# Optimization experiments

Measured on AMD Instinct MI355X. Metric: run time of the kernel, lower is better.

## Reference

```python
import math
import jax, jax.numpy as jnp
from jax import lax
import numpy as np

D_MODEL = 1024
BATCH = 8
SEQ = 2048
DEPTH = 4

N_MIXERS = 4
HEAD_DIM = 64
ROPE_THETA = 500000.0
ROT_DIM = HEAD_DIM // 4
NEG_INF = -1e30
RMS_EPS = 1e-6
Q_BLOCK = 128

DIL_PAIRS = ((128, 1), (512, 4), (2048, 16))
A_HEADS_PER_GROUP = 5
A_HEADS = A_HEADS_PER_GROUP * len(DIL_PAIRS)
BAND_BLOCK = 64

B_HEADS = 16
B_Q_RANK = 256
B_KV_RANK = 128
B_NOPE = 64
B_ROPE = 32
B_V = 64

C_HEADS = 16
GRID_W = 64
NA_ROWS = 8
NA_COLS = 16

D_HEADS = 8
D_HEAD = 64

MLP_HIDDEN = 4 * D_MODEL
PLE_DIM = 256


def rmsnorm(x, g):
    xf = x.astype(jnp.float32)
    y = xf * lax.rsqrt(jnp.mean(xf * xf, axis=-1, keepdims=True) + RMS_EPS)
    return (y * g.astype(jnp.float32)).astype(x.dtype)


def rope_tables(seq_len, rot_dim):
    inv = ROPE_THETA ** (-jnp.arange(0, rot_dim, 2, dtype=jnp.float32) / rot_dim)
    ang = jnp.arange(seq_len, dtype=jnp.float32)[:, None] * inv[None, :]
    return jnp.cos(ang), jnp.sin(ang)


def apply_rope(x, cos, sin):
    r = cos.shape[-1]
    c = cos.astype(x.dtype)
    s = sin.astype(x.dtype)
    x1, x2, rest = x[..., :r], x[..., r:2 * r], x[..., 2 * r:]
    return jnp.concatenate([x1 * c - x2 * s, x2 * c + x1 * s, rest], axis=-1)


def banded_attention(q, k, v, half):
    Z, L, dh = q.shape
    qb = math.gcd(L, BAND_BLOCK)
    nb = L // qb
    kw = qb + 2 * half
    kp = jnp.pad(k, ((0, 0), (half, half), (0, 0)))
    vp = jnp.pad(v, ((0, 0), (half, half), (0, 0)))
    idx = np.arange(nb)[:, None] * qb + np.arange(kw)[None, :]
    kb = kp[:, idx]
    vb = vp[:, idx]
    rel = np.arange(kw)[None, :] - half - np.arange(qb)[:, None]
    kpos = idx - half
    valid = (np.abs(rel) <= half)[None] & ((kpos >= 0) & (kpos < L))[:, None, :]
    s = jnp.einsum('znqd,znkd->znqk', q.reshape(Z, nb, qb, dh), kb).astype(jnp.float32) * (dh ** -0.5)
    s = jnp.where(valid, s, NEG_INF)
    m = jnp.max(s, axis=-1, keepdims=True)
    e = jnp.exp(s - m)
    l = jnp.sum(e, axis=-1, keepdims=True)
    o = jnp.einsum('znqk,znkd->znqd', (e / l).astype(v.dtype), vb)
    lse = (m + jnp.log(l))[..., 0]
    return o.reshape(Z, L, dh), lse.reshape(Z, L)


def dense_block_attention(q, k, v, scale):
    B, H, S, dq = q.shape
    nb = S // Q_BLOCK
    qb = q.reshape(B, H, nb, Q_BLOCK, dq).transpose(2, 0, 1, 3, 4)

    def one(qi):
        s = jnp.einsum('bhqd,bhkd->bhqk', qi, k).astype(jnp.float32) * scale
        pr = jax.nn.softmax(s, axis=-1)
        return jnp.einsum('bhqk,bhkd->bhqd', pr.astype(v.dtype), v)

    o = lax.map(one, qb)
    return o.transpose(1, 2, 0, 3, 4).reshape(B, H, S, v.shape[-1])


def diff_block_attention(q1, q2, k1, k2, v, lam, scale):
    B, H, S, d = q1.shape
    nb = S // Q_BLOCK
    blk = lambda t: t.reshape(B, H, nb, Q_BLOCK, d).transpose(2, 0, 1, 3, 4)

    def one(qs):
        a, b = qs
        p1 = jax.nn.softmax(jnp.einsum('bhqd,bhkd->bhqk', a, k1).astype(jnp.float32) * scale, axis=-1)
        p2 = jax.nn.softmax(jnp.einsum('bhqd,bhkd->bhqk', b, k2).astype(jnp.float32) * scale, axis=-1)
        return jnp.einsum('bhqk,bhkd->bhqd', (p1 - lam * p2).astype(v.dtype), v)

    o = lax.map(one, (blk(q1), blk(q2)))
    return o.transpose(1, 2, 0, 3, 4).reshape(B, H, S, v.shape[-1])


def neighborhood_attention(q, k, v, rpb):
    B, H, S, dh = q.shape
    rows = S // GRID_W
    kh = min(NA_ROWS, rows)
    cb = NA_COLS
    kcw = 2 * NA_COLS
    ncb = GRID_W // cb
    starts = np.clip(np.arange(ncb) * cb - NA_COLS // 2, 0, GRID_W - kcw)
    key_cols = starts[:, None] + np.arange(kcw)[None, :]
    q_cols = np.arange(GRID_W).reshape(ncb, cb)
    win0 = np.clip(q_cols - NA_COLS // 2, 0, GRID_W - NA_COLS)[..., None]
    kc = key_cols[:, None, :]
    col_mask = (kc >= win0) & (kc < win0 + NA_COLS)
    col_off = np.clip(kc - q_cols[..., None] + NA_COLS - 1, 0, 2 * NA_COLS - 2)
    rpb_cols = rpb[:, :, col_off]
    grid = lambda t: t.reshape(B, H, rows, GRID_W, dh).transpose(2, 0, 1, 3, 4)
    qg, kg, vg = grid(q), grid(k), grid(v)
    scale = dh ** -0.5

    def one_row(r):
        rs = jnp.clip(r - kh // 2, 0, rows - kh)
        q_r = lax.dynamic_index_in_dim(qg, r, 0, keepdims=False).reshape(B, H, ncb, cb, dh)
        k_r = lax.dynamic_slice_in_dim(kg, rs, kh, 0)[:, :, :, key_cols]
        v_r = lax.dynamic_slice_in_dim(vg, rs, kh, 0)[:, :, :, key_cols]
        s = jnp.einsum('bhnqd,rbhnkd->bhnqrk', q_r, k_r).astype(jnp.float32) * scale
        row_off = rs + jnp.arange(kh) - r + NA_ROWS - 1
        bias = rpb_cols[:, row_off].astype(jnp.float32).transpose(0, 2, 3, 1, 4)
        s = jnp.where(col_mask[:, :, None, :], s + bias[None], NEG_INF)
        pr = jax.nn.softmax(s.reshape(B, H, ncb, cb, kh * kcw), axis=-1).reshape(s.shape)
        o = jnp.einsum('bhnqrk,rbhnkd->bhnqd', pr.astype(v.dtype), v_r)
        return o.reshape(B, H, GRID_W, dh)

    o = lax.map(one_row, jnp.arange(rows))
    return o.transpose(1, 2, 0, 3, 4).reshape(B, H, S, dh)


def _by_stride(t, dil):
    B, G, S, dh = t.shape
    return t.reshape(B, G, S // dil, dil, dh).transpose(0, 1, 3, 2, 4).reshape(B * G * dil, S // dil, dh)


def dilated_window_mixer(h, w_qkv, w_o, cos, sin):
    B, S, _ = h.shape
    G = A_HEADS_PER_GROUP
    qkv = (h @ w_qkv).reshape(B, S, 3, A_HEADS, HEAD_DIM).transpose(2, 0, 3, 1, 4)
    q = apply_rope(qkv[0], cos, sin)
    k = apply_rope(qkv[1], cos, sin)
    v = qkv[2]
    outs, lses = [], []
    for g, (window, dil) in enumerate(DIL_PAIRS):
        sl = slice(g * G, (g + 1) * G)
        half = window // (2 * dil)
        o, lse = banded_attention(_by_stride(q[:, sl], dil), _by_stride(k[:, sl], dil),
                                  _by_stride(v[:, sl], dil), half)
        outs.append(o.reshape(B, G, dil, S // dil, HEAD_DIM).transpose(0, 1, 3, 2, 4).reshape(B, G, S, HEAD_DIM))
        lses.append(lse.reshape(B, G, dil, S // dil).transpose(0, 1, 3, 2).reshape(B, G, S))
    alpha = jax.nn.softmax(jnp.stack(lses, axis=0), axis=0)
    o = jnp.concatenate([outs[g] * alpha[g][..., None].astype(h.dtype) for g in range(len(DIL_PAIRS))], axis=1)
    return o.transpose(0, 2, 1, 3).reshape(B, S, A_HEADS * HEAD_DIM) @ w_o


def latent_attention_mixer(h, w_in, q_norm, w_uq, kv_norm, w_ukv, w_o, cos, sin):
    B, S, _ = h.shape
    z = h @ w_in
    c_q = z[..., :B_Q_RANK]
    c_kv = z[..., B_Q_RANK:B_Q_RANK + B_KV_RANK]
    k_rope = z[..., B_Q_RANK + B_KV_RANK:]
    q = (rmsnorm(c_q, q_norm) @ w_uq).reshape(B, S, B_HEADS, B_NOPE + B_ROPE).transpose(0, 2, 1, 3)
    kv = (rmsnorm(c_kv, kv_norm) @ w_ukv).reshape(B, S, B_HEADS, B_NOPE + B_V).transpose(0, 2, 1, 3)
    q = jnp.concatenate([q[..., :B_NOPE], apply_rope(q[..., B_NOPE:], cos, sin)], axis=-1)
    k_rope = jnp.broadcast_to(apply_rope(k_rope, cos, sin)[:, None], (B, B_HEADS, S, B_ROPE))
    k = jnp.concatenate([kv[..., :B_NOPE], k_rope], axis=-1)
    v = kv[..., B_NOPE:]
    o = dense_block_attention(q, k, v, (B_NOPE + B_ROPE) ** -0.5)
    return o.transpose(0, 2, 1, 3).reshape(B, S, B_HEADS * B_V) @ w_o


def neighborhood_mixer(h, w_qkv, rpb, w_o):
    B, S, _ = h.shape
    qkv = (h @ w_qkv).reshape(B, S, 3, C_HEADS, HEAD_DIM).transpose(2, 0, 3, 1, 4)
    o = neighborhood_attention(qkv[0], qkv[1], qkv[2], rpb)
    return o.transpose(0, 2, 1, 3).reshape(B, S, C_HEADS * HEAD_DIM) @ w_o


def differential_mixer(h, w_qkv, lq1, lk1, lq2, lk2, subln, w_o, cos, sin, lambda_init):
    B, S, _ = h.shape
    q, k, v = jnp.split(h @ w_qkv, 3, axis=-1)
    q = apply_rope(q.reshape(B, S, 2 * D_HEADS, D_HEAD).transpose(0, 2, 1, 3), cos, sin).reshape(B, D_HEADS, 2, S, D_HEAD)
    k = apply_rope(k.reshape(B, S, 2 * D_HEADS, D_HEAD).transpose(0, 2, 1, 3), cos, sin).reshape(B, D_HEADS, 2, S, D_HEAD)
    v = v.reshape(B, S, D_HEADS, 2 * D_HEAD).transpose(0, 2, 1, 3)
    f32 = jnp.float32
    lam = (jnp.exp(jnp.sum(lq1.astype(f32) * lk1.astype(f32)))
           - jnp.exp(jnp.sum(lq2.astype(f32) * lk2.astype(f32))) + lambda_init)
    o = diff_block_attention(q[:, :, 0], q[:, :, 1], k[:, :, 0], k[:, :, 1], v, lam, D_HEAD ** -0.5)
    o = rmsnorm(o, subln) * (1.0 - lambda_init)
    return o.transpose(0, 2, 1, 3).reshape(B, S, 2 * D_HEADS * D_HEAD) @ w_o


def sq_relu_mlp(h, w_up, w_down):
    return jnp.square(jax.nn.relu(h @ w_up)) @ w_down


def setup_inputs(seed: int = 0) -> dict:
    key = jax.random.key(seed)
    keys = iter(jax.random.split(key, 40))

    def nrm(shape, scale):
        return jax.random.normal(next(keys), shape, jnp.float32) * scale

    def gain(shape):
        return 1.0 + nrm(shape, 0.02)

    nA, nB, nC, nD = (len(range(m, DEPTH, N_MIXERS)) for m in range(N_MIXERS))
    D = D_MODEL
    return {
        "x": nrm((BATCH, SEQ, D), 1.0),
        "p": nrm((DEPTH, BATCH, SEQ, PLE_DIM), 1.0),
        "a_norm": gain((nA, D)),
        "a_w_qkv": nrm((nA, D, 3 * A_HEADS * HEAD_DIM), D ** -0.5),
        "a_w_o": nrm((nA, A_HEADS * HEAD_DIM, D), (A_HEADS * HEAD_DIM) ** -0.5),
        "b_norm": gain((nB, D)),
        "b_w_in": nrm((nB, D, B_Q_RANK + B_KV_RANK + B_ROPE), D ** -0.5),
        "b_q_norm": gain((nB, B_Q_RANK)),
        "b_w_uq": nrm((nB, B_Q_RANK, B_HEADS * (B_NOPE + B_ROPE)), B_Q_RANK ** -0.5),
        "b_kv_norm": gain((nB, B_KV_RANK)),
        "b_w_ukv": nrm((nB, B_KV_RANK, B_HEADS * (B_NOPE + B_V)), B_KV_RANK ** -0.5),
        "b_w_o": nrm((nB, B_HEADS * B_V, D), (B_HEADS * B_V) ** -0.5),
        "c_norm": gain((nC, D)),
        "c_w_qkv": nrm((nC, D, 3 * C_HEADS * HEAD_DIM), D ** -0.5),
        "c_rpb": nrm((nC, C_HEADS, 2 * NA_ROWS - 1, 2 * NA_COLS - 1), 0.02),
        "c_w_o": nrm((nC, C_HEADS * HEAD_DIM, D), (C_HEADS * HEAD_DIM) ** -0.5),
        "d_norm": gain((nD, D)),
        "d_w_qkv": nrm((nD, D, 3 * 2 * D_HEADS * D_HEAD), D ** -0.5),
        "d_lambda_q1": nrm((nD, D_HEAD), 0.1),
        "d_lambda_k1": nrm((nD, D_HEAD), 0.1),
        "d_lambda_q2": nrm((nD, D_HEAD), 0.1),
        "d_lambda_k2": nrm((nD, D_HEAD), 0.1),
        "d_subln": gain((nD, 2 * D_HEAD)),
        "d_w_o": nrm((nD, 2 * D_HEADS * D_HEAD, D), (2 * D_HEADS * D_HEAD) ** -0.5),
        "mlp_norm": gain((DEPTH, D)),
        "w_up": nrm((DEPTH, D, MLP_HIDDEN), D ** -0.5),
        "w_down": nrm((DEPTH, MLP_HIDDEN, D), MLP_HIDDEN ** -0.5),
# ... rest of the reference not shown
```

## Files before the change

kernel.hip:

```cpp
#include <hip/hip_runtime.h>
#include <hip/hip_cooperative_groups.h>
#include <cstdio>
#include <cstdint>
namespace cg = cooperative_groups;

namespace pg8 {
#define PG8_LAS __attribute__((address_space(3)))
typedef unsigned short bf16_t;
typedef short bf16x8 __attribute__((ext_vector_type(8)));
typedef float f32x4 __attribute__((ext_vector_type(4)));
typedef unsigned u32x4 __attribute__((ext_vector_type(4)));
constexpr int BM = 256, BK = 64, HALF = 128, HTB = HALF * BK * 2  , STAGE_BYTES = 8 * HTB, NXCD = 8, WGM = 8;

__host__ __device__ __forceinline__ int lds_byte(int r, int c) { const int st = (r >> 4) * 2 + (c >> 5), rr = r & 15, cc = c & 31, ob = rr * 64 + cc * 2; return st * 1024 + (ob ^ (((ob >> 9) & 1) << 5)); }
__host__ __device__ __forceinline__ void stage_rc(int b, int& R, int& C) { const int st = b / 1024, sb = b % 1024, swz = sb ^ (((sb >> 9) & 1) << 5); R = (st >> 1) * 16 + swz / 64; C = (st & 1) * 32 + (swz % 64) / 2; }
__host__ __device__ __forceinline__ int perm32(int rho) { const int n = rho >> 4, i = rho & 15; return 8 * (i >> 2) + 4 * n + (i & 3); }

struct Unit { int pm, pn; };
struct Gemm { const bf16_t* A; const bf16_t* Bt; int M, N, K; };

struct StaticOrder {
    int nM, nN, nwg, G, c;
    __host__ __device__ void init(int M, int N, int G_, int c_) { nM = M / BM; nN = N / BM; nwg = nM * nN; G = G_; c = c_; }
    __host__ __device__ bool next(int i, Unit& u) const {
// ... 252 lines not shown
    }
    __syncthreads();
}

enum { EPI_QK = 0, EPI_VT, EPI_RESID, EPI_SQRELU, EPI_BF16, EPI_GATE, EPI_F32, EPI_MLAQ };
struct EpiP {
    void* o0; void* o1; const void* aux; const float* tab;
    int ld, qcols, kcols, heads, hstride, rope, dil, dv;
    const float* rs_in;
    float* rs_out;
    bf16* xb_out;
    float qscale;
};
__device__ __forceinline__ int dil_of_head(int head) { return head < 5 ? 1 : (head < 10 ? 4 : 16); }
__device__ __forceinline__ int perm_pos(int s, int dil) { return (s % dil) * (SEQ / dil) + s / dil; }

__device__ __forceinline__ float rowsum16(const float* r) {
    const f32x4 a = *(const f32x4*)r, b = *(const f32x4*)(r + 4), c = *(const f32x4*)(r + 8), d = *(const f32x4*)(r + 12);
    return (((a[0] + a[1]) + (a[2] + a[3])) + ((b[0] + b[1]) + (b[2] + b[3]))) + (((c[0] + c[1]) + (c[2] + c[3])) + ((d[0] + d[1]) + (d[2] + d[3])));
}
template <int MODE> struct Epi {
    static constexpr bool PERM = true, AFTER_DRAIN = false;
    EpiP p;
    struct Pre { f32x4 rs[4]; f32x4 xa[2][2]; u32x4 tw[2]; f32x4 tb[4]; };
    __device__ __forceinline__ void prefetch(Pre& q, const pg8::Unit& u, int wr, int wc, int fr, int fq, int ai, int m) const {
        const int row = u.pm * 256 + ai * 128 + wr * 64 + m * 16 + fr;
        if (MODE != EPI_VT && p.rs_in) { const float* r = p.rs_in + (size_t)row * 16;
#pragma unroll
            for (int j = 0; j < 4; ++j) q.rs[j] = *(const f32x4*)(r + 4 * j); }
        if constexpr (MODE == EPI_RESID || MODE == EPI_GATE) {
#pragma unroll
            for (int bj = 0; bj < 2; ++bj) {
                const int col0 = u.pn * 256 + bj * 128 + wc * 32 + 8 * fq;
                const float* bp = (MODE == EPI_RESID ? (const float*)p.aux : (const float*)p.o0) + (size_t)row * p.ld + col0;
                q.xa[bj][0] = *(const f32x4*)bp; q.xa[bj][1] = *(const f32x4*)(bp + 4);
                if constexpr (MODE == EPI_GATE) q.tw[bj] = *(const u32x4*)((const bf16*)p.aux + (size_t)row * p.ld + col0);
            }
        }
        if constexpr (MODE == EPI_QK) { if (p.rope) { const float* t = p.tab + (row & 2047) * 16;
#pragma unroll
            for (int j = 0; j < 4; ++j) q.tb[j] = *(const f32x4*)(t + 4 * j); } }
    }
    __device__ __forceinline__ void operator()(const pg8::f32x4 (&acc)[2][2][4][2], const pg8::Unit& u, int wr, int wc, int fr_in, int fq_in) const {
        const int l_ = lane_id_here(), fr = l_ & 15, fq = l_ >> 4;
        (void)fr_in; (void)fq_in;
        float rst_tok = 1.f;
        if (MODE == EPI_VT && p.rs_in) rst_tok = rsqrtf(rowsum16(p.rs_in + (size_t)(u.pn * 256 + 128 * (l_ >> 5) + 32 * wc + (l_ & 31)) * 16) * (1.f / DM) + RMS_EPS);
        Pre q0; prefetch(q0, u, wr, wc, fr, fq, 0, 0);
#pragma unroll
        for (int step = 0; step < 8; ++step) {
            const int ai = step >> 2, m = step & 3;
            Pre q1; if (step < 7) prefetch(q1, u, wr, wc, fr, fq, (step + 1) >> 2, (step + 1) & 3);
            {
                const int row = u.pm * 256 + ai * 128 + wr * 64 + m * 16 + fr;
                float rstd = 1.f;
                if (MODE != EPI_VT && p.rs_in) { const f32x4 a = q0.rs[0], b = q0.rs[1], c = q0.rs[2], d = q0.rs[3];
                    rstd = rsqrtf(((((a[0] + a[1]) + (a[2] + a[3])) + ((b[0] + b[1]) + (b[2] + b[3]))) + (((c[0] + c[1]) + (c[2] + c[3])) + ((d[0] + d[1]) + (d[2] + d[3])))) * (1.f / DM) + RMS_EPS); }
                float ss = 0.f;
#pragma unroll
// ... 49 lines not shown
                                const f32x4 c0 = *(const f32x4*)(t + jb), c1 = *(const f32x4*)(t + jb + 4), s0 = *(const f32x4*)(t + 16 + jb), s1 = *(const f32x4*)(t + 16 + jb + 4);
#pragma unroll
                                for (int j = 0; j < 4; ++j) { v[j] = v[j] * c0[j] + sg * pr[j] * s0[j]; v[4 + j] = v[4 + j] * c1[j] + sg * pr[4 + j] * s1[j]; }
                            }
                            bf16* dst = (bf16*)p.o0 + ((size_t)(b * 16 + head) * SEQ + s) * 96 + w0;
                            u32x4 w; w.x = pk2(v[0], v[1]); w.y = pk2(v[2], v[3]); w.z = pk2(v[4], v[5]); w.w = pk2(v[6], v[7]);
                            *(u32x4*)dst = w;
                        }
                    } else if constexpr (MODE == EPI_VT) {
                        if (row < p.qcols) {
                            const int head = row / p.dv, d = row - head * p.dv;
                            const int b = col0 >> 11, s0 = col0 & 2047;
                            bf16* base = (bf16*)p.o0 + (size_t)(b * p.heads + head) * p.dv * SEQ + (size_t)d * 64;
                            const int dil = p.dil ? dil_of_head(head) : 1;
                            if (dil == 1) {
                                u32x4 w; w.x = pk2(v[0], v[1]); w.y = pk2(v[2], v[3]); w.z = pk2(v[4], v[5]); w.w = pk2(v[6], v[7]);
                                *(u32x4*)(base + (size_t)(s0 >> 6) * (p.dv * 64) + (s0 & 63)) = w;
                            } else {
#pragma unroll
                                for (int j = 0; j < 8; ++j) { const int pp = perm_pos(s0 + j, dil); base[(size_t)(pp >> 6) * (p.dv * 64) + (pp & 63)] = (bf16)(pk2(v[j], 0.f) & 0xffffu); }
                            }
                        }
                    } else if constexpr (MODE == EPI_RESID) {
                        float* op = (float*)p.o0 + (size_t)row * p.ld + col0;
                        const f32x4 b0 = q0.xa[bj][0], b1 = q0.xa[bj][1];
#pragma unroll
                        for (int j = 0; j < 4; ++j) { v[j] += b0[j]; v[4 + j] += b1[j]; }
                        *(f32x4*)op = (f32x4){v[0], v[1], v[2], v[3]};
                        *(f32x4*)(op + 4) = (f32x4){v[4], v[5], v[6], v[7]};
                        if (p.xb_out) {
                            u32x4 w; w.x = pk2(v[0], v[1]); w.y = pk2(v[2], v[3]); w.z = pk2(v[4], v[5]); w.w = pk2(v[6], v[7]);
                            *(u32x4*)(p.xb_out + (size_t)row * p.ld + col0) = w;
#pragma unroll
                            for (int j = 0; j < 8; ++j) ss += v[j] * v[j];
                        }
                    } else if constexpr (MODE == EPI_SQRELU) {
#pragma unroll
                        for (int j = 0; j < 8; ++j) { const float r = fmaxf(v[j], 0.f); v[j] = r * r; }
                        u32x4 w; w.x = pk2(v[0], v[1]); w.y = pk2(v[2], v[3]); w.z = pk2(v[4], v[5]); w.w = pk2(v[6], v[7]);
                        *(u32x4*)((bf16*)p.o0 + (size_t)row * p.ld + col0) = w;
                    } else if constexpr (MODE == EPI_BF16) {
                        u32x4 w; w.x = pk2(v[0], v[1]); w.y = pk2(v[2], v[3]); w.z = pk2(v[4], v[5]); w.w = pk2(v[6], v[7]);
                        *(u32x4*)((bf16*)p.o0 + (size_t)row * p.ld + col0) = w;
                    } else if constexpr (MODE == EPI_GATE) {
                        float* xp = (float*)p.o0 + (size_t)row * p.ld + col0;
                        const u32x4 tw = q0.tw[bj];
                        float t[8];
                        t[0] = __uint_as_float(tw.x << 16); t[1] = __uint_as_float(tw.x & 0xffff0000u); t[2] = __uint_as_float(tw.y << 16); t[3] = __uint_as_float(tw.y & 0xffff0000u);
                        t[4] = __uint_as_float(tw.z << 16); t[5] = __uint_as_float(tw.z & 0xffff0000u); t[6] = __uint_as_float(tw.w << 16); t[7] = __uint_as_float(tw.w & 0xffff0000u);
                        f32x4 x0 = q0.xa[bj][0], x1 = q0.xa[bj][1];
#pragma unroll
                        for (int j = 0; j < 4; ++j) { x0[j] += t[j] / (1.f + __expf(-v[j])); x1[j] += t[4 + j] / (1.f + __expf(-v[4 + j])); }
                        *(f32x4*)xp = x0; *(f32x4*)(xp + 4) = x1;
                        if (p.xb_out) {
                            u32x4 w; w.x = pk2(x0[0], x0[1]); w.y = pk2(x0[2], x0[3]); w.z = pk2(x1[0], x1[1]); w.w = pk2(x1[2], x1[3]);
                            *(u32x4*)(p.xb_out + (size_t)row * p.ld + col0) = w;
#pragma unroll
                            for (int j = 0; j < 4; ++j) ss += x0[j] * x0[j] + x1[j] * x1[j];
                        }
                    } else if constexpr (MODE == EPI_F32) {
                        float* op = (float*)p.o0 + (size_t)row * p.ld + col0;
                        *(f32x4*)op = (f32x4){v[0], v[1], v[2], v[3]}; *(f32x4*)(op + 4) = (f32x4){v[4], v[5], v[6], v[7]};
                    }
                }
                if ((MODE == EPI_RESID || MODE == EPI_GATE) && p.rs_out) {
                    ss += shfl_idx(ss, l_ ^ 16); ss += shfl_idx(ss, l_ ^ 32);
                    if (fq == 0) p.rs_out[(size_t)row * 16 + u.pn * 4 + wc] = ss;
                }
            }
            asm volatile("" ::: "memory");
            q0 = q1;
        }
    }
};

template <int MODE>
// ... 23 lines not shown
    const auto r = __builtin_amdgcn_permlane32_swap(__float_as_uint(x), __float_as_uint(x), false, false);
    return vmax3(m_other, __uint_as_float(r[0]), __uint_as_float(r[1]));
}
#define MFMA32(a, b, c) __builtin_amdgcn_mfma_f32_32x32x16_bf16((a), (b), (c), 0, 0, 0)

template <int MODE>
__device__ __forceinline__ void attn_phase_(LAS unsigned char* lds, const AttnP& P, const int tid_in) {
    constexpr int DQ = (MODE == 1) ? 96 : 64, DV = (MODE == 3) ? 128 : 64;
    constexpr int H = (MODE == 0) ? 15 : (MODE == 3 ? 8 : 16);
    constexpr int HQ = (MODE == 3) ? 16 : H;
    constexpr int NPASS = (MODE == 3) ? 2 : 1;
    constexpr int KROW = DQ * 2 + 16, VROW = 136;
    constexpr int NKS = DQ / 16, NDB = DV / 32;
    constexpr int KCH = 64 * (DQ / 8);
    constexpr int VCH = DV * 8;
    constexpr int NU = NB * H * 8;
    constexpr int KBUF = 64 * KROW, VBUF = DV * VROW;
    constexpr int K_OFF = 0, V_OFF = 2 * 13312, B_OFF = V_OFF + 2 * 17408;
    static_assert(KBUF <= 13312 && VBUF <= 17408, "attention LDS map");
    int tid_o = tid_in; asm volatile("" : "+v"(tid_o));
    const int tid = tid_o, lane = tid & 63, wave = __builtin_amdgcn_readfirstlane(tid >> 6), r32 = lane & 31, h = lane >> 5;
    LAS float* ldsB = (LAS float*)(lds + B_OFF);

    if (wave >= 4) __builtin_amdgcn_s_setprio(1);
    float lam = 0.f;
    if constexpr (MODE == 3) {
        const float a1 = wave_sum(P.lq1[lane] * P.lk1[lane]), a2 = wave_sum(P.lq2[lane] * P.lk2[lane]);
        lam = __expf(a1) - __expf(a2) + P.lambda_init;
    }

    int bx = blockIdx.x, gx = gridDim.x; asm volatile("" : "+s"(bx), "+s"(gx));
    const bool xmap = (gx & 7) == 0; const int xcd = bx & 7, nslot = gx >> 3;
    for (int it = xmap ? (bx >> 3) : bx; ; it += xmap ? nslot : gx) {
        int unit;
        if (xmap) { const int bh_ = (it >> 3) * 8 + xcd; if (bh_ >= NB * H) break; unit = bh_ * 8 + (it & 7); } else { if (it >= NU) break; unit = it; }
        const int qb = unit & 7, bh = unit >> 3, head = bh % H, b = bh / H;
        int kt_lo = 0, kt_hi = 32;
        if constexpr (MODE == 0) { kt_lo = max(0, qb * 4 - 1); kt_hi = min(32, qb * 4 + 5); }
        if constexpr (MODE == 2) { const int r0 = qb * 4; kt_lo = min(max(r0 - 4, 0), 24); kt_hi = min(max(r0 - 1, 0), 24) + 8; }
        const int wq0 = qb * 256 + wave * 32, qpos = wq0 + r32;
        int dil = 1, L = SEQ;
        if constexpr (MODE == 0) { dil = dil_of_head(head); L = SEQ / dil; }
        int qr = 0, qc = 0, rs = 0, win0 = 0;
        if constexpr (MODE == 2) { qr = qpos >> 6; qc = qpos & 63; rs = min(max(qr - 4, 0), 24); win0 = min(max(qc - 8, 0), 48); }
        if constexpr (MODE == 2) {
            __syncthreads();
            for (int i = tid; i < 15 * 31; i += NTHREADS) ldsB[i] = P.rpb[head * 465 + i] * LOG2E;
// ... 181 lines not shown
                        for (int g = 0; g < 4; ++g) {
                            const int d = db * 32 + 8 * g + 4 * h;
                            const f32x4 gn = *(const f32x4*)(P.subln + d);
                            u32x2 w; w.x = pk2(O[db][4 * g] * rstd * gn[0], O[db][4 * g + 1] * rstd * gn[1]); w.y = pk2(O[db][4 * g + 2] * rstd * gn[2], O[db][4 * g + 3] * rstd * gn[3]);
                            *(u32x2*)(orow + d) = w;
                        }
                }
            } else {
                int tok = qpos;
                if constexpr (MODE == 0) tok = (qpos % L) * dil + qpos / L;
                bf16* orow = P.O + (size_t)(b * SEQ + tok) * DM + head * 64;
#pragma unroll
                for (int db = 0; db < NDB; ++db)
#pragma unroll
                    for (int g = 0; g < 4; ++g) {
                        const int d = db * 32 + 8 * g + 4 * h;
                        u32x2 w; w.x = pk2(O[db][4 * g], O[db][4 * g + 1]); w.y = pk2(O[db][4 * g + 2], O[db][4 * g + 3]);
                        *(u32x2*)(orow + d) = w;
                    }
                if constexpr (MODE == 0) { if (h == 0) P.lse[(size_t)head * M + b * SEQ + tok] = mrun * (1.f / LOG2E) + __logf(ltot); }
            }
        }
    }
    __builtin_amdgcn_s_setprio(0);
    __syncthreads();
#undef GLOAD_K
#undef GLOAD_V
#undef LSTORE_K
#undef LSTORE_V
#undef QK_TILE
#undef TILE_SKIP
}

__device__ __forceinline__ void tr_item(const float* W, int ldw, int col0, bf16* WT, int ldt, int row0, int k0, int n0, LAS float* scr, int lane, const float* gain) {
    const int c = lane & 7;
    f32x4 g0 = {1.f, 1.f, 1.f, 1.f}, g1 = g0;
    if (gain) { g0 = *(const f32x4*)(gain + k0 + 8 * c); g1 = *(const f32x4*)(gain + k0 + 8 * c + 4); }
    float wv[32];
    const float* wp = W + (size_t)(k0 + (lane >> 5)) * ldw + col0 + n0 + (lane & 31);
#pragma unroll
    for (int i = 0; i < 32; ++i) wv[i] = wp[(size_t)(2 * i) * ldw];
#pragma unroll
    for (int i = 0; i < 32; ++i) scr[(2 * i + (lane >> 5)) * 33 + (lane & 31)] = wv[i];
    asm volatile("s_waitcnt lgkmcnt(0)" ::: "memory");
#pragma unroll
    for (int j = 0; j < 4; ++j) { const int n = (lane >> 3) + 8 * j; const LAS float* s = scr + (8 * c) * 33 + n;
        u32x4 o; o.x = pk2(s[0 * 33] * g0[0], s[1 * 33] * g0[1]); o.y = pk2(s[2 * 33] * g0[2], s[3 * 33] * g0[3]); o.z = pk2(s[4 * 33] * g1[0], s[5 * 33] * g1[1]); o.w = pk2(s[6 * 33] * g1[2], s[7 * 33] * g1[3]);
// ... 65 lines not shown
        const float o1 = x1 * cs - x2 * sn, o2 = x2 * cs + x1 * sn;
        const int head = lane >> 2, j0 = (lane & 3) * 4;
        float r1[4], r2[4];
#pragma unroll
        for (int q = 0; q < 4; ++q) { r1[q] = shfl_idx(o1, j0 + q); r2[q] = shfl_idx(o2, j0 + q); }
        bf16* kr = Kb + ((size_t)(b * 16 + head) * SEQ + s) * 96 + 64;
        *(u32x2*)(kr + j0) = (u32x2){pk2(r1[0], r1[1]), pk2(r1[2], r1[3])};
        *(u32x2*)(kr + 16 + j0) = (u32x2){pk2(r2[0], r2[1]), pk2(r2[2], r2[3])};
    }
}

__device__ __forceinline__ void xb_rowss_pass(const float* Xs, bf16* XBo, float* RS, int lane, int gw, int ngw) {
    for (int m = gw; m < M; m += ngw) {
        const f32x4* xr = (const f32x4*)(Xs + (size_t)m * DM) + lane; f32x4 v[4]; float s = 0.f;
#pragma unroll
        for (int j = 0; j < 4; ++j) { v[j] = xr[64 * j]; s += (v[j].x * v[j].x + v[j].y * v[j].y) + (v[j].z * v[j].z + v[j].w * v[j].w); }
        s = wave_sum(s);
        unsigned long long* o8 = (unsigned long long*)(XBo + (size_t)m * DM) + lane;
#pragma unroll
        for (int j = 0; j < 4; ++j) o8[64 * j] = (unsigned long long)pk2(v[j].x, v[j].y) | ((unsigned long long)pk2(v[j].z, v[j].w) << 32);
        if (lane < 16) RS[(size_t)m * 16 + lane] = (lane == 0) ? s : 0.f;
    }
}
__device__ __forceinline__ void final_norm_rs_pass(float* Xs, const float* g, const float* RS, int lane, int gw, int ngw) {
    for (int m = gw; m < M; m += ngw) {
        f32x4* xr = (f32x4*)(Xs + (size_t)m * DM) + lane; const f32x4* gr = (const f32x4*)g + lane;
        const float rstd = rsqrtf(rowsum16(RS + (size_t)m * 16) * (1.f / DM) + RMS_EPS);
#pragma unroll
        for (int j = 0; j < 4; ++j) { const f32x4 v = xr[64 * j], gg = gr[64 * j]; xr[64 * j] = (f32x4){v.x * rstd * gg.x, v.y * rstd * gg.y, v.z * rstd * gg.z, v.w * rstd * gg.w}; }
    }
}

struct TrState { float wv[32]; f32x4 g0, g1; bf16* dst; int ldt; };
struct TrJob { int idx; unsigned src_off; int ldw, col0, ncols, K; unsigned dst_off; int ldt, row0, gidx, goff, item0; };
constexpr int N_TRJOBS = 60;
constexpr int N_TR_ITEMS = 26000;
__constant__ TrJob tr_jobs[N_TRJOBS + 1] = {
    {3, 0u, 2880, 0, 1920, 1024, 4194304u, 1024, 0, 2, 0, 0},
    {3, 0u, 2880, 1920, 960, 1024, 8388608u, 1024, 0, 2, 0, 960},
    {4, 0u, 1024, 0, 1024, 960, 10485760u, 1024, 0, -1, 0, 1440},
    {6, 0u, 416, 0, 416, 1024, 12582912u, 1024, 0, 5, 0, 1920},
    {8, 0u, 1536, 0, 1536, 256, 13631488u, 256, 0, -1, 0, 2128},
    {10, 0u, 2048, 0, 64, 128, 14417920u, 128, 0, -1, 0, 2320},
    {10, 0u, 2048, 64, 64, 128, 14680064u, 128, 0, -1, 0, 2324},
    {10, 0u, 2048, 128, 64, 128, 14417920u, 128, 64, -1, 0, 2328},
    {10, 0u, 2048, 192, 64, 128, 14680064u, 128, 64, -1, 0, 2332},
    {10, 0u, 2048, 256, 64, 128, 14417920u, 128, 128, -1, 0, 2336},
    {10, 0u, 2048, 320, 64, 128, 14680064u, 128, 128, -1, 0, 2340},
    {10, 0u, 2048, 384, 64, 128, 14417920u, 128, 192, -1, 0, 2344},
    {10, 0u, 2048, 448, 64, 128, 14680064u, 128, 192, -1, 0, 2348},
    {10, 0u, 2048, 512, 64, 128, 14417920u, 128, 256, -1, 0, 2352},
    {10, 0u, 2048, 576, 64, 128, 14680064u, 128, 256, -1, 0, 2356},
// ... 60 lines not shown
#ifndef REP_P0
#define REP_P0 1
#endif
#ifndef REP_QKV
#define REP_QKV 1
#endif
#ifndef REP_UP
#define REP_UP 1
#endif
#ifndef REP_SYNC
#define REP_SYNC 1
#endif
struct Args { const float* in[31]; float* out; unsigned char* ws; int ph_lo, ph_hi; };
#define CAS __attribute__((address_space(4)))
__device__ __forceinline__ const float* in_ptr(int idx) {
    const CAS char* ka = (const CAS char*)__builtin_amdgcn_kernarg_segment_ptr(); asm volatile("" : "+s"(ka));
    return (const float*)*(const __attribute__((address_space(1))) float* const CAS*)(ka + idx * 8);
}

__global__ void __launch_bounds__(NTHREADS, 2) fwd_kernel(Args args) {
    extern __shared__ __attribute__((aligned(16))) unsigned char lds_raw[];
    LAS unsigned char* lds = (LAS unsigned char*)lds_raw;
    cg::grid_group grid = cg::this_grid();
#define X ((float*)(__attribute__((address_space(1))) float*)args.out)
#define HN ((bf16*)(ws + WS_HN))
#define PB ((bf16*)(ws + WS_PB))
#define Qb ((bf16*)(ws + WS_BIG + BIG_Q))
#define Kb ((bf16*)(ws + WS_BIG + BIG_K))
#define Vb ((bf16*)(ws + WS_BIG + BIG_V))
#define Ob ((bf16*)(ws + WS_BIG + BIG_O))
#define Hb ((bf16*)(ws + WS_BIG))
#define Tb ((bf16*)(ws + WS_BIG + BIG_O))
#define XBM ((bf16*)(ws + WS_BIG + BIG_O))
#define RS(i) ((float*)(ws + WS_RS) + (size_t)((i) % 3) * M * 16)
#define Zb ((float*)(ws + WS_HN))
#define CQN ((bf16*)(ws + WS_BIG + BIG_O))
#define CKVN ((bf16*)(ws + WS_BIG + BIG_O + 8 * MiB))
#define tabp ((float*)(ws + WS_TABP))
#define tabl ((float*)(ws + WS_TABL))
#define lse ((float*)(ws + WS_LSE))
    const int wave_s = __builtin_amdgcn_readfirstlane(threadIdx.x >> 6);
    volatile LAS unsigned* xb_st = (volatile LAS unsigned*)(lds + 131072 + 64);
    if (threadIdx.x == 0) { xb_st[0] = 0u; xb_st[1] = 0u; }
    __syncthreads();
    XcdBarrier xb = xcd_barrier_post((unsigned*)args.ws, xb_st, threadIdx.x == 0);
    int ph = 0;
#define run_gemm(MODE, ...) run_gemm_<MODE>(__VA_ARGS__, wave_s)
// ... 44 lines not shown
            const bool isl = r >= 8; const int j = isl ? r - 8 : r; const float rot = isl ? 32.f : 16.f;
            const float inv = exp2f(-(2.f * (float)j / rot) * 18.931568569324174f);
            double rev = (double)s * (double)inv * 0.15915494309189535; rev -= floor(rev);
            const float cs = __builtin_amdgcn_cosf((float)rev), sn = __builtin_amdgcn_sinf((float)rev);
            if (isl) { tabl[s * 32 + j] = cs; tabl[s * 32 + 16 + j] = sn; } else { tabp[s * 16 + j] = cs; tabp[s * 16 + 8 + j] = sn; }
        }
        xb_rowss_pass(in_ptr(0), XBM, RS(0), lane, gw, ngw);
    PHASE_END_R

#pragma unroll
    for (int layer = 0; layer < 4; ++layer) {
        if (layer == 0) {
            PHASE_BEGIN_R(REP_QKV)
                { EpiP e{Qb, Kb, nullptr, tabp, 0, 960, 960, 15, 64, 1, 1, 64, RS(0), nullptr, nullptr, LOG2E * 0.125f}; run_gemm(EPI_QK, lds, XBM, WB(W_A_QK), M, 2048, DM, e); }
                { EpiP e{Vb, nullptr, nullptr, nullptr, 0, 960, 0, 15, 0, 0, 1, 64, RS(0), nullptr, nullptr}; run_gemm(EPI_VT, lds, WB(W_A_V), XBM, 1024, M, DM, e); }
            PHASE_END_R
            PHASE_BEGIN
                { AttnP a{Qb, Kb, Vb, Ob, lse, nullptr, nullptr, nullptr, nullptr, nullptr, nullptr, nullptr, 0.f, 0}; for (int rep_ = 0; rep_ < REP_ATTN_A; ++rep_) attn_phase(0, lds, a); }
            PHASE_END
            PHASE_BEGIN
                mix_pass(Ob, lse, lane, gw, ngw);
            PHASE_END
            PHASE_BEGIN
                { EpiP e{X, nullptr, in_ptr(0), nullptr, DM, 0, 0, 0, 0, 0, 0, 0, nullptr, RS(1), HN}; run_gemm(EPI_RESID, lds, Ob, WB(W_A_O), M, DM, DM, e); }
                pconv_pass(in_ptr(1), PB, lane, gw, ngw);
            PHASE_END
        } else if (layer == 1) {
            PHASE_BEGIN
                { EpiP e{Zb, nullptr, nullptr, nullptr, 512, 0, 0, 0, 0, 0, 0, 0, RS(3), nullptr, nullptr}; run_gemm(EPI_F32, lds, XBM, WB(W_B_IN), M, 512, DM, e); }
            PHASE_END
            PHASE_BEGIN
                mla_norm_pass(Zb, in_ptr(7), in_ptr(9), tabl, CQN, CKVN, Kb, lane, gw, ngw);
            PHASE_END
            PHASE_BEGIN
                { EpiP e{Qb, nullptr, nullptr, tabl, 0, 0, 0, 16, 96, 1, 0, 0, nullptr, nullptr, nullptr, LOG2E * 0.10206207261596575f}; run_gemm(EPI_MLAQ, lds, CQN, WB(W_B_UQ), M, 1536, 256, e); }
                { EpiP e{nullptr, Kb, nullptr, nullptr, 0, 0, 1024, 16, 96, 0, 0, 0, nullptr, nullptr, nullptr}; run_gemm(EPI_QK, lds, CKVN, WB(W_B_K), M, 1024, 128, e); }
                { EpiP e{Vb, nullptr, nullptr, nullptr, 0, 1024, 0, 16, 0, 0, 0, 64, nullptr, nullptr, nullptr}; run_gemm(EPI_VT, lds, WB(W_B_V), CKVN, 1024, M, 128, e); }
            PHASE_END
            PHASE_BEGIN
                { AttnP a{Qb, Kb, Vb, Ob, nullptr, nullptr, nullptr, nullptr, nullptr, nullptr, nullptr, nullptr, 0.f, 0}; for (int rep_ = 0; rep_ < REP_ATTN_B; ++rep_) attn_phase(1, lds, a); }
            PHASE_END
            PHASE_BEGIN
                { EpiP e{X, nullptr, X, nullptr, DM, 0, 0, 0, 0, 0, 0, 0, nullptr, RS(4), HN}; run_gemm(EPI_RESID, lds, Ob, WB(W_B_O), M, DM, DM, e); }
                pconv_pass(in_ptr(1) + (size_t)1 * M * 256, PB, lane, gw, ngw);
            PHASE_END
        } else if (layer == 2) {
            PHASE_BEGIN_R(REP_QKV)
                { EpiP e{Qb, Kb, nullptr, nullptr, 0, 1024, 1024, 16, 64, 0, 0, 64, RS(6), nullptr, nullptr, LOG2E * 0.125f}; run_gemm(EPI_QK, lds, XBM, WB(W_C_QK), M, 2048, DM, e); }
                { EpiP e{Vb, nullptr, nullptr, nullptr, 0, 1024, 0, 16, 0, 0, 0, 64, RS(6), nullptr, nullptr}; run_gemm(EPI_VT, lds, WB(W_C_V), XBM, 1024, M, DM, e); }
            PHASE_END_R
            PHASE_BEGIN
                { AttnP a{Qb, Kb, Vb, Ob, nullptr, in_ptr(14), nullptr, nullptr, nullptr, nullptr, nullptr, nullptr, 0.f, 0}; for (int rep_ = 0; rep_ < REP_ATTN_C; ++rep_) attn_phase(2, lds, a); }
            PHASE_END
            PHASE_BEGIN
                { EpiP e{X, nullptr, X, nullptr, DM, 0, 0, 0, 0, 0, 0, 0, nullptr, RS(7), HN}; run_gemm(EPI_RESID, lds, Ob, WB(W_C_O), M, DM, DM, e); }
                pconv_pass(in_ptr(1) + (size_t)2 * M * 256, PB, lane, gw, ngw);
            PHASE_END
        } else {
            PHASE_BEGIN_R(REP_QKV)
                { EpiP e{Qb, Kb, nullptr, tabp, 0, 1024, 1024, 16, 64, 1, 0, 64, RS(9), nullptr, nullptr, LOG2E * 0.125f}; run_gemm(EPI_QK, lds, XBM, WB(W_D_QK), M, 2048, DM, e); }
                { EpiP e{Vb, nullptr, nullptr, nullptr, 0, 1024, 0, 8, 0, 0, 0, 128, RS(9), nullptr, nullptr}; run_gemm(EPI_VT, lds, WB(W_D_V), XBM, 1024, M, DM, e); }
            PHASE_END_R
            PHASE_BEGIN
                { const float li = 0.8f - 0.6f * 0.40656965974059917f;
                  AttnP a{Qb, Kb, Vb, Ob, nullptr, nullptr, in_ptr(18), in_ptr(19), in_ptr(20), in_ptr(21), in_ptr(22), (float*)HN, li, 0}; for (int rep_ = 0; rep_ < REP_ATTN_D; ++rep_) attn_phase(3, lds, a); }
            PHASE_END
            PHASE_BEGIN
                { EpiP e{X, nullptr, X, nullptr, DM, 0, 0, 0, 0, 0, 0, 0, nullptr, RS(10), HN}; run_gemm(EPI_RESID, lds, Ob, WB(W_D_O), M, DM, DM, e); }
                pconv_pass(in_ptr(1) + (size_t)3 * M * 256, PB, lane, gw, ngw);
            PHASE_END
        }
        const size_t wl = W_L + (size_t)layer * W_L_STRIDE;
        PHASE_BEGIN_R(REP_UP)
            { EpiP e{Hb, nullptr, nullptr, nullptr, FF, 0, 0, 0, 0, 0, 0, 0, RS(3 * layer + 1), nullptr, nullptr}; run_gemm(EPI_SQRELU, lds, HN, WB(wl + W_L_UP), M, FF, DM, e); }
            { EpiP e{Tb, nullptr, nullptr, nullptr, DM, 0, 0, 0, 0, 0, 0, 0, nullptr, nullptr, nullptr}; run_gemm(EPI_BF16, lds, PB, WB(wl + W_L_PROJ), M, DM, 256, e); }
        PHASE_END_R
        PHASE_BEGIN
            { EpiP e{X, nullptr, X, nullptr, DM, 0, 0, 0, 0, 0, 0, 0, nullptr, RS(3 * layer + 2), HN}; run_gemm(EPI_RESID, lds, Hb, WB(wl + W_L_DOWN), M, DM, FF, e); }
        PHASE_END
        PHASE_BEGIN
            { EpiP e{X, nullptr, Tb, nullptr, DM, 0, 0, 0, 0, 0, 0, 0, RS(3 * layer + 2), RS(3 * layer + 3), XBM}; run_gemm(EPI_GATE, lds, HN, WB(wl + W_L_GATE), M, DM, DM, e); }
        PHASE_END
    }
    PHASE_BEGIN
        final_norm_rs_pass(X, in_ptr(30), RS(12), lane, gw, ngw);
    PHASE_END
}
constexpr int N_PHASES = 1 + 4 + 5 + 3 + 3 + 4 * 3 + 1;

#ifndef MULTI_LAUNCH
#define MULTI_LAUNCH 0
#endif
extern "C" void kernel_launch(void* const* d_in, const int* in_sizes, int n_in, void* d_out, int out_size, void* d_ws, size_t ws_size, hipStream_t stream) {
    static int grid = 0;
    if (grid == 0) {
        if (n_in != 31 || ws_size < WS_END) { fprintf(stderr, "kernel_launch: unexpected inputs (n_in %d, ws %zu, need %zu)\n", n_in, ws_size, (size_t)WS_END); grid = -1; return; }
        int dev = 0, cus = 0, per_cu = 0;
        hipGetDevice(&dev); hipDeviceGetAttribute(&cus, hipDeviceAttributeMultiprocessorCount, dev);
        if (hipFuncSetAttribute((const void*)fwd_kernel, hipFuncAttributeMaxDynamicSharedMemorySize, LDS_BYTES) != hipSuccess) { fprintf(stderr, "kernel_launch: hipFuncSetAttribute failed\n"); grid = -1; return; }
        hipOccupancyMaxActiveBlocksPerMultiprocessor(&per_cu, (const void*)fwd_kernel, NTHREADS, LDS_BYTES);
        (void)hipGetLastError();
        if (per_cu < 1) per_cu = 1;
        grid = cus * 1;
        fprintf(stderr, "kernel_launch: cus %d per_cu %d grid %d\n", cus, per_cu, grid);
    }
    if (grid < 0) return;
    if (hipMemsetAsync(d_ws, 0, 16384, stream) != hipSuccess) { fprintf(stderr, "kernel_launch: memset of the barrier words failed\n"); return; }
    Args a{};
// ... 12 lines not shown
```

Before: 2.991 ms.

## Keep residual stream in bf16 instead of fp32 and drop attention wave priority

Result: faster. 2.708 ms (-9.5%).

```diff
diff --git a/kernel.hip b/kernel.hip
--- a/kernel.hip
+++ b/kernel.hip
@@ -298,7 +298,7 @@
 template <int MODE> struct Epi {
     static constexpr bool PERM = true, AFTER_DRAIN = false;
     EpiP p;
-    struct Pre { f32x4 rs[4]; f32x4 xa[2][2]; u32x4 tw[2]; f32x4 tb[4]; };
+    struct Pre { f32x4 rs[4]; f32x4 xa[2][2]; u32x4 tw[2]; u32x4 xw[2]; f32x4 tb[4]; };
     __device__ __forceinline__ void prefetch(Pre& q, const pg8::Unit& u, int wr, int wc, int fr, int fq, int ai, int m) const {
         const int row = u.pm * 256 + ai * 128 + wr * 64 + m * 16 + fr;
         if (MODE != EPI_VT && p.rs_in) { const float* r = p.rs_in + (size_t)row * 16;
@@ -308,9 +308,13 @@
 #pragma unroll
             for (int bj = 0; bj < 2; ++bj) {
                 const int col0 = u.pn * 256 + bj * 128 + wc * 32 + 8 * fq;
-                const float* bp = (MODE == EPI_RESID ? (const float*)p.aux : (const float*)p.o0) + (size_t)row * p.ld + col0;
-                q.xa[bj][0] = *(const f32x4*)bp; q.xa[bj][1] = *(const f32x4*)(bp + 4);
-                if constexpr (MODE == EPI_GATE) q.tw[bj] = *(const u32x4*)((const bf16*)p.aux + (size_t)row * p.ld + col0);
+                if constexpr (MODE == EPI_RESID) {
+                    if (p.rope) { const float* bp = (const float*)p.aux + (size_t)row * p.ld + col0; q.xa[bj][0] = *(const f32x4*)bp; q.xa[bj][1] = *(const f32x4*)(bp + 4); }
+                    else q.xw[bj] = *(const u32x4*)((const bf16*)p.aux + (size_t)row * p.ld + col0);
+                } else {
+                    q.xw[bj] = *(const u32x4*)((const bf16*)p.o1 + (size_t)row * p.ld + col0);
+                    q.tw[bj] = *(const u32x4*)((const bf16*)p.aux + (size_t)row * p.ld + col0);
+                }
             }
         }
         if constexpr (MODE == EPI_QK) { if (p.rope) { const float* t = p.tab + (row & 2047) * 16;
@@ -406,12 +410,12 @@
                             }
                         }
                     } else if constexpr (MODE == EPI_RESID) {
-                        float* op = (float*)p.o0 + (size_t)row * p.ld + col0;
-                        const f32x4 b0 = q0.xa[bj][0], b1 = q0.xa[bj][1];
-#pragma unroll
-                        for (int j = 0; j < 4; ++j) { v[j] += b0[j]; v[4 + j] += b1[j]; }
-                        *(f32x4*)op = (f32x4){v[0], v[1], v[2], v[3]};
-                        *(f32x4*)(op + 4) = (f32x4){v[4], v[5], v[6], v[7]};
+                        if (p.rope) { const f32x4 b0 = q0.xa[bj][0], b1 = q0.xa[bj][1];
+#pragma unroll
+                            for (int j = 0; j < 4; ++j) { v[j] += b0[j]; v[4 + j] += b1[j]; }
+                        } else { const u32x4 xw = q0.xw[bj];
+                            v[0] += __uint_as_float(xw.x << 16); v[1] += __uint_as_float(xw.x & 0xffff0000u); v[2] += __uint_as_float(xw.y << 16); v[3] += __uint_as_float(xw.y & 0xffff0000u);
+                            v[4] += __uint_as_float(xw.z << 16); v[5] += __uint_as_float(xw.z & 0xffff0000u); v[6] += __uint_as_float(xw.w << 16); v[7] += __uint_as_float(xw.w & 0xffff0000u); }
                         if (p.xb_out) {
                             u32x4 w; w.x = pk2(v[0], v[1]); w.y = pk2(v[2], v[3]); w.z = pk2(v[4], v[5]); w.w = pk2(v[6], v[7]);
                             *(u32x4*)(p.xb_out + (size_t)row * p.ld + col0) = w;
@@ -427,15 +431,14 @@
                         u32x4 w; w.x = pk2(v[0], v[1]); w.y = pk2(v[2], v[3]); w.z = pk2(v[4], v[5]); w.w = pk2(v[6], v[7]);
                         *(u32x4*)((bf16*)p.o0 + (size_t)row * p.ld + col0) = w;
                     } else if constexpr (MODE == EPI_GATE) {
-                        float* xp = (float*)p.o0 + (size_t)row * p.ld + col0;
-                        const u32x4 tw = q0.tw[bj];
+                        const u32x4 tw = q0.tw[bj], xw = q0.xw[bj];
                         float t[8];
                         t[0] = __uint_as_float(tw.x << 16); t[1] = __uint_as_float(tw.x & 0xffff0000u); t[2] = __uint_as_float(tw.y << 16); t[3] = __uint_as_float(tw.y & 0xffff0000u);
                         t[4] = __uint_as_float(tw.z << 16); t[5] = __uint_as_float(tw.z & 0xffff0000u); t[6] = __uint_as_float(tw.w << 16); t[7] = __uint_as_float(tw.w & 0xffff0000u);
-                        f32x4 x0 = q0.xa[bj][0], x1 = q0.xa[bj][1];
+                        f32x4 x0 = {__uint_as_float(xw.x << 16), __uint_as_float(xw.x & 0xffff0000u), __uint_as_float(xw.y << 16), __uint_as_float(xw.y & 0xffff0000u)};
+                        f32x4 x1 = {__uint_as_float(xw.z << 16), __uint_as_float(xw.z & 0xffff0000u), __uint_as_float(xw.w << 16), __uint_as_float(xw.w & 0xffff0000u)};
 #pragma unroll
                         for (int j = 0; j < 4; ++j) { x0[j] += t[j] / (1.f + __expf(-v[j])); x1[j] += t[4 + j] / (1.f + __expf(-v[4 + j])); }
-                        *(f32x4*)xp = x0; *(f32x4*)(xp + 4) = x1;
                         if (p.xb_out) {
                             u32x4 w; w.x = pk2(x0[0], x0[1]); w.y = pk2(x0[2], x0[3]); w.z = pk2(x1[0], x1[1]); w.w = pk2(x1[2], x1[3]);
                             *(u32x4*)(p.xb_out + (size_t)row * p.ld + col0) = w;
@@ -505,7 +508,6 @@
     const int tid = tid_o, lane = tid & 63, wave = __builtin_amdgcn_readfirstlane(tid >> 6), r32 = lane & 31, h = lane >> 5;
     LAS float* ldsB = (LAS float*)(lds + B_OFF);
 
-    if (wave >= 4) __builtin_amdgcn_s_setprio(1);
     float lam = 0.f;
     if constexpr (MODE == 3) {
         const float a1 = wave_sum(P.lq1[lane] * P.lk1[lane]), a2 = wave_sum(P.lq2[lane] * P.lk2[lane]);
@@ -733,7 +735,6 @@
             }
         }
     }
-    __builtin_amdgcn_s_setprio(0);
     __syncthreads();
 #undef GLOAD_K
 #undef GLOAD_V
@@ -845,12 +846,13 @@
         if (lane < 16) RS[(size_t)m * 16 + lane] = (lane == 0) ? s : 0.f;
     }
 }
-__device__ __forceinline__ void final_norm_rs_pass(float* Xs, const float* g, const float* RS, int lane, int gw, int ngw) {
+__device__ __forceinline__ void final_norm_rs_pass(const bf16* XBs, float* Out, const float* g, const float* RS, int lane, int gw, int ngw) {
     for (int m = gw; m < M; m += ngw) {
-        f32x4* xr = (f32x4*)(Xs + (size_t)m * DM) + lane; const f32x4* gr = (const f32x4*)g + lane;
+        const u32x2* xr = (const u32x2*)(XBs + (size_t)m * DM) + lane; f32x4* orow = (f32x4*)(Out + (size_t)m * DM) + lane; const f32x4* gr = (const f32x4*)g + lane;
         const float rstd = rsqrtf(rowsum16(RS + (size_t)m * 16) * (1.f / DM) + RMS_EPS);
 #pragma unroll
-        for (int j = 0; j < 4; ++j) { const f32x4 v = xr[64 * j], gg = gr[64 * j]; xr[64 * j] = (f32x4){v.x * rstd * gg.x, v.y * rstd * gg.y, v.z * rstd * gg.z, v.w * rstd * gg.w}; }
+        for (int j = 0; j < 4; ++j) { const u32x2 w = xr[64 * j]; const f32x4 gg = gr[64 * j];
+            orow[64 * j] = (f32x4){__uint_as_float(w.x << 16) * rstd * gg.x, __uint_as_float(w.x & 0xffff0000u) * rstd * gg.y, __uint_as_float(w.y << 16) * rstd * gg.z, __uint_as_float(w.y & 0xffff0000u) * rstd * gg.w}; }
     }
 }
 
@@ -957,7 +959,8 @@
     extern __shared__ __attribute__((aligned(16))) unsigned char lds_raw[];
     LAS unsigned char* lds = (LAS unsigned char*)lds_raw;
     cg::grid_group grid = cg::this_grid();
-#define X ((float*)(__attribute__((address_space(1))) float*)args.out)
+#define XOUT ((float*)(__attribute__((address_space(1))) float*)args.out)
+#define XD ((bf16*)(__attribute__((address_space(1))) bf16*)args.out)
 #define HN ((bf16*)(ws + WS_HN))
 #define PB ((bf16*)(ws + WS_PB))
 #define Qb ((bf16*)(ws + WS_BIG + BIG_Q))
@@ -1048,12 +1051,12 @@
                 mix_pass(Ob, lse, lane, gw, ngw);
             PHASE_END
             PHASE_BEGIN
-                { EpiP e{X, nullptr, in_ptr(0), nullptr, DM, 0, 0, 0, 0, 0, 0, 0, nullptr, RS(1), HN}; run_gemm(EPI_RESID, lds, Ob, WB(W_A_O), M, DM, DM, e); }
+                { EpiP e{nullptr, nullptr, in_ptr(0), nullptr, DM, 0, 0, 0, 0, 1, 0, 0, nullptr, RS(1), HN}; run_gemm(EPI_RESID, lds, Ob, WB(W_A_O), M, DM, DM, e); }
                 pconv_pass(in_ptr(1), PB, lane, gw, ngw);
             PHASE_END
         } else if (layer == 1) {
             PHASE_BEGIN
-                { EpiP e{Zb, nullptr, nullptr, nullptr, 512, 0, 0, 0, 0, 0, 0, 0, RS(3), nullptr, nullptr}; run_gemm(EPI_F32, lds, XBM, WB(W_B_IN), M, 512, DM, e); }
+                { EpiP e{Zb, nullptr, nullptr, nullptr, 512, 0, 0, 0, 0, 0, 0, 0, RS(3), nullptr, nullptr}; run_gemm(EPI_F32, lds, XD, WB(W_B_IN), M, 512, DM, e); }
             PHASE_END
             PHASE_BEGIN
                 mla_norm_pass(Zb, in_ptr(7), in_ptr(9), tabl, CQN, CKVN, Kb, lane, gw, ngw);
@@ -1067,32 +1070,32 @@
                 { AttnP a{Qb, Kb, Vb, Ob, nullptr, nullptr, nullptr, nullptr, nullptr, nullptr, nullptr, nullptr, 0.f, 0}; for (int rep_ = 0; rep_ < REP_ATTN_B; ++rep_) attn_phase(1, lds, a); }
             PHASE_END
             PHASE_BEGIN
-                { EpiP e{X, nullptr, X, nullptr, DM, 0, 0, 0, 0, 0, 0, 0, nullptr, RS(4), HN}; run_gemm(EPI_RESID, lds, Ob, WB(W_B_O), M, DM, DM, e); }
+                { EpiP e{nullptr, nullptr, XD, nullptr, DM, 0, 0, 0, 0, 0, 0, 0, nullptr, RS(4), HN}; run_gemm(EPI_RESID, lds, Ob, WB(W_B_O), M, DM, DM, e); }
                 pconv_pass(in_ptr(1) + (size_t)1 * M * 256, PB, lane, gw, ngw);
             PHASE_END
         } else if (layer == 2) {
             PHASE_BEGIN_R(REP_QKV)
-                { EpiP e{Qb, Kb, nullptr, nullptr, 0, 1024, 1024, 16, 64, 0, 0, 64, RS(6), nullptr, nullptr, LOG2E * 0.125f}; run_gemm(EPI_QK, lds, XBM, WB(W_C_QK), M, 2048, DM, e); }
-                { EpiP e{Vb, nullptr, nullptr, nullptr, 0, 1024, 0, 16, 0, 0, 0, 64, RS(6), nullptr, nullptr}; run_gemm(EPI_VT, lds, WB(W_C_V), XBM, 1024, M, DM, e); }
+                { EpiP e{Qb, Kb, nullptr, nullptr, 0, 1024, 1024, 16, 64, 0, 0, 64, RS(6), nullptr, nullptr, LOG2E * 0.125f}; run_gemm(EPI_QK, lds, XD, WB(W_C_QK), M, 2048, DM, e); }
+                { EpiP e{Vb, nullptr, nullptr, nullptr, 0, 1024, 0, 16, 0, 0, 0, 64, RS(6), nullptr, nullptr}; run_gemm(EPI_VT, lds, WB(W_C_V), XD, 1024, M, DM, e); }
             PHASE_END_R
             PHASE_BEGIN
                 { AttnP a{Qb, Kb, Vb, Ob, nullptr, in_ptr(14), nullptr, nullptr, nullptr, nullptr, nullptr, nullptr, 0.f, 0}; for (int rep_ = 0; rep_ < REP_ATTN_C; ++rep_) attn_phase(2, lds, a); }
             PHASE_END
             PHASE_BEGIN
-                { EpiP e{X, nullptr, X, nullptr, DM, 0, 0, 0, 0, 0, 0, 0, nullptr, RS(7), HN}; run_gemm(EPI_RESID, lds, Ob, WB(W_C_O), M, DM, DM, e); }
+                { EpiP e{nullptr, nullptr, XD, nullptr, DM, 0, 0, 0, 0, 0, 0, 0, nullptr, RS(7), HN}; run_gemm(EPI_RESID, lds, Ob, WB(W_C_O), M, DM, DM, e); }
                 pconv_pass(in_ptr(1) + (size_t)2 * M * 256, PB, lane, gw, ngw);
             PHASE_END
         } else {
             PHASE_BEGIN_R(REP_QKV)
-                { EpiP e{Qb, Kb, nullptr, tabp, 0, 1024, 1024, 16, 64, 1, 0, 64, RS(9), nullptr, nullptr, LOG2E * 0.125f}; run_gemm(EPI_QK, lds, XBM, WB(W_D_QK), M, 2048, DM, e); }
-                { EpiP e{Vb, nullptr, nullptr, nullptr, 0, 1024, 0, 8, 0, 0, 0, 128, RS(9), nullptr, nullptr}; run_gemm(EPI_VT, lds, WB(W_D_V), XBM, 1024, M, DM, e); }
+                { EpiP e{Qb, Kb, nullptr, tabp, 0, 1024, 1024, 16, 64, 1, 0, 64, RS(9), nullptr, nullptr, LOG2E * 0.125f}; run_gemm(EPI_QK, lds, XD, WB(W_D_QK), M, 2048, DM, e); }
+                { EpiP e{Vb, nullptr, nullptr, nullptr, 0, 1024, 0, 8, 0, 0, 0, 128, RS(9), nullptr, nullptr}; run_gemm(EPI_VT, lds, WB(W_D_V), XD, 1024, M, DM, e); }
             PHASE_END_R
             PHASE_BEGIN
                 { const float li = 0.8f - 0.6f * 0.40656965974059917f;
                   AttnP a{Qb, Kb, Vb, Ob, nullptr, nullptr, in_ptr(18), in_ptr(19), in_ptr(20), in_ptr(21), in_ptr(22), (float*)HN, li, 0}; for (int rep_ = 0; rep_ < REP_ATTN_D; ++rep_) attn_phase(3, lds, a); }
             PHASE_END
             PHASE_BEGIN
-                { EpiP e{X, nullptr, X, nullptr, DM, 0, 0, 0, 0, 0, 0, 0, nullptr, RS(10), HN}; run_gemm(EPI_RESID, lds, Ob, WB(W_D_O), M, DM, DM, e); }
+                { EpiP e{nullptr, nullptr, XD, nullptr, DM, 0, 0, 0, 0, 0, 0, 0, nullptr, RS(10), HN}; run_gemm(EPI_RESID, lds, Ob, WB(W_D_O), M, DM, DM, e); }
                 pconv_pass(in_ptr(1) + (size_t)3 * M * 256, PB, lane, gw, ngw);
             PHASE_END
         }
@@ -1102,14 +1105,14 @@
             { EpiP e{Tb, nullptr, nullptr, nullptr, DM, 0, 0, 0, 0, 0, 0, 0, nullptr, nullptr, nullptr}; run_gemm(EPI_BF16, lds, PB, WB(wl + W_L_PROJ), M, DM, 256, e); }
         PHASE_END_R
         PHASE_BEGIN
-            { EpiP e{X, nullptr, X, nullptr, DM, 0, 0, 0, 0, 0, 0, 0, nullptr, RS(3 * layer + 2), HN}; run_gemm(EPI_RESID, lds, Hb, WB(wl + W_L_DOWN), M, DM, FF, e); }
+            { EpiP e{nullptr, nullptr, HN, nullptr, DM, 0, 0, 0, 0, 0, 0, 0, nullptr, RS(3 * layer + 2), HN}; run_gemm(EPI_RESID, lds, Hb, WB(wl + W_L_DOWN), M, DM, FF, e); }
         PHASE_END
         PHASE_BEGIN
-            { EpiP e{X, nullptr, Tb, nullptr, DM, 0, 0, 0, 0, 0, 0, 0, RS(3 * layer + 2), RS(3 * layer + 3), XBM}; run_gemm(EPI_GATE, lds, HN, WB(wl + W_L_GATE), M, DM, DM, e); }
+            { EpiP e{nullptr, HN, Tb, nullptr, DM, 0, 0, 0, 0, 0, 0, 0, RS(3 * layer + 2), RS(3 * layer + 3), (layer < 3) ? XD : XBM}; run_gemm(EPI_GATE, lds, HN, WB(wl + W_L_GATE), M, DM, DM, e); }
         PHASE_END
     }
     PHASE_BEGIN
-        final_norm_rs_pass(X, in_ptr(30), RS(12), lane, gw, ngw);
+        final_norm_rs_pass(XBM, XOUT, in_ptr(30), RS(12), lane, gw, ngw);
     PHASE_END
 }
 constexpr int N_PHASES = 1 + 4 + 5 + 3 + 3 + 4 * 3 + 1;
```
